# Kernel tuning notes

Measured on AMD Instinct MI355X. Metric: run time of the kernel, lower is better.

Reference implementation:

```python
"""Hybrid post-norm (DeepNorm) decoder layer with parallel head groups.

Each layer runs three sub-layers. Each one reads the current residual stream, which the
previous LayerNorm has already normalised, and updates it as x <- LN(alpha*x + f(x)).
  1. Hybrid token mixer. One combined input projection D -> [pool | lru_x | lru_gate] feeds
     two parallel head groups, each half of the mixing width:
       A: multi-scale causal pooling, 4 channel groups with trailing windows 2/4/8/16
          (cumulative-sum form), mean minus token, per-group linear map, per-channel scale.
       B: Griffin recurrent branch. Width-4 causal depthwise conv, then RG-LRU
          (block-diagonal gates, associative scan), multiplied by a GeLU gate branch.
     The head-group outputs are concatenated and passed through one output projection.
  2. 4-head cross-attention from every position into 256 fixed memory tokens.
  3. Squared-ReLU MLP (hidden 4*D).
Inputs:  x (BATCH, SEQ, D_MODEL), mem (BATCH, 256, D_MODEL), per-layer params stacked on a DEPTH axis.
Output:  (BATCH, SEQ, D_MODEL).
"""
import jax, jax.numpy as jnp
from jax import lax

D_MODEL = 2048
BATCH = 4
SEQ = 4096
DEPTH = 1

MIX_WIDTH = D_MODEL
POOL_WIDTH = MIX_WIDTH // 2
LRU_WIDTH = MIX_WIDTH - POOL_WIDTH
POOL_WINDOWS = (2, 4, 8, 16)
N_POOL_GROUPS = len(POOL_WINDOWS)
POOL_GROUP = POOL_WIDTH // N_POOL_GROUPS
LRU_HEADS = 8
LRU_HEAD_DIM = LRU_WIDTH // LRU_HEADS
CONV_WIDTH = 4
LRU_C = 8.0
N_MEM = 256
XATTN_HEADS = 4
XATTN_HEAD_DIM = D_MODEL // XATTN_HEADS
D_FF = 4 * D_MODEL
LN_EPS = 1e-5
DEEPNORM_ALPHA = (2.0 * DEPTH) ** 0.25
DEEPNORM_BETA = (8.0 * DEPTH) ** -0.25


def layer_norm(x, g, b):
    xf = x.astype(jnp.float32)
    mu = jnp.mean(xf, axis=-1, keepdims=True)
    var = jnp.mean(jnp.square(xf - mu), axis=-1, keepdims=True)
    y = (xf - mu) * lax.rsqrt(var + LN_EPS)
    return (y * g.astype(jnp.float32) + b.astype(jnp.float32)).astype(x.dtype)


def multiscale_pool(u, w_pool, b_pool, pool_scale):
    B, S, _ = u.shape
    uf = u.astype(jnp.float32).reshape(B, S, N_POOL_GROUPS, POOL_GROUP)
    csum = jnp.cumsum(uf, axis=1)
    t = jnp.arange(S)
    means = []
    for g, w in enumerate(POOL_WINDOWS):
        c = csum[:, :, g]
        c_prev = jnp.pad(c, ((0, 0), (w, 0), (0, 0)))[:, :S]
        cnt = jnp.minimum(t + 1, w).astype(jnp.float32)[None, :, None]
        means.append((c - c_prev) / cnt)
    mixed = (jnp.stack(means, axis=2) - uf).astype(u.dtype)
    y = jnp.einsum('bsgc,gcd->bsgd', mixed, w_pool) + b_pool
    return y.reshape(B, S, POOL_WIDTH) * pool_scale


def causal_depthwise_conv(x, w, b):
    S = x.shape[1]
    xp = jnp.pad(x, ((0, 0), (CONV_WIDTH - 1, 0), (0, 0)))
    y = xp[:, 0:S] * w[0]
    for k in range(1, CONV_WIDTH):
        y = y + xp[:, k:k + S] * w[k]
    return y + b


def rg_lru(x, w_a, b_a, w_x, b_x, lam):
    B, S, _ = x.shape
    xh = x.reshape(B, S, LRU_HEADS, LRU_HEAD_DIM)
    r = jax.nn.sigmoid(jnp.einsum('bshi,hij->bshj', xh, w_a) + b_a).reshape(B, S, LRU_WIDTH)
    i = jax.nn.sigmoid(jnp.einsum('bshi,hij->bshj', xh, w_x) + b_x).reshape(B, S, LRU_WIDTH)
    log_a = -LRU_C * r.astype(jnp.float32) * jax.nn.softplus(-lam.astype(jnp.float32))
    a = jnp.exp(log_a)
    mult = jnp.sqrt(-jnp.expm1(2.0 * log_a))
    mult = jnp.where((jnp.arange(S) == 0)[None, :, None], 1.0, mult)
    bterm = mult * (i * x).astype(jnp.float32)

    def combine(lhs, rhs):
        a1, b1 = lhs
        a2, b2 = rhs
        return a1 * a2, a2 * b1 + b2

    _, h = lax.associative_scan(combine, (a, bterm), axis=1)
    return h.astype(x.dtype)


def hybrid_mixer(x, w_in, conv_w, conv_b, w_a, b_a, w_x, b_x, lam,
                 w_pool, b_pool, pool_scale, w_out):
    proj = x @ w_in
    u_pool = proj[..., :POOL_WIDTH]
    u_lru = proj[..., POOL_WIDTH:POOL_WIDTH + LRU_WIDTH]
    u_gate = proj[..., POOL_WIDTH + LRU_WIDTH:]
    y_pool = multiscale_pool(u_pool, w_pool, b_pool, pool_scale)
    h = rg_lru(causal_depthwise_conv(u_lru, conv_w, conv_b), w_a, b_a, w_x, b_x, lam)
    y_lru = h * jax.nn.gelu(u_gate)
    return jnp.concatenate([y_pool, y_lru], axis=-1) @ w_out


def memory_cross_attention(x, mem, w_q, w_k, w_v, w_o):
    B, S, _ = x.shape
    M = mem.shape[1]
    q = (x @ w_q).reshape(B, S, XATTN_HEADS, XATTN_HEAD_DIM)
    k = (mem @ w_k).reshape(B, M, XATTN_HEADS, XATTN_HEAD_DIM)
    v = (mem @ w_v).reshape(B, M, XATTN_HEADS, XATTN_HEAD_DIM)
    s = jnp.einsum('bqhd,bmhd->bhqm', q, k).astype(jnp.float32) * (XATTN_HEAD_DIM ** -0.5)
    p = jax.nn.softmax(s, axis=-1).astype(v.dtype)
    o = jnp.einsum('bhqm,bmhd->bqhd', p, v).reshape(B, S, D_MODEL)
    return o @ w_o


def squared_relu_mlp(x, w1, w2):
    return jnp.square(jax.nn.relu(x @ w1)) @ w2


def setup_inputs(seed: int = 0) -> dict:
    key = jax.random.key(seed)
    ks = jax.random.split(key, 32)
    f32 = jnp.float32

    def nrm(k, shape, scale):
        return jax.random.normal(k, shape, f32) * scale

    L = DEPTH
    u = jax.random.uniform(ks[10], (L, LRU_WIDTH), f32, 0.9, 0.999)
    s = u ** (1.0 / LRU_C)
    lam = jnp.log(s) - jnp.log1p(-s)
    return {
        "x": nrm(ks[0], (BATCH, SEQ, D_MODEL), 1.0),
        "mem": nrm(ks[1], (BATCH, N_MEM, D_MODEL), 1.0),
        "w_in": nrm(ks[2], (L, D_MODEL, POOL_WIDTH + 2 * LRU_WIDTH), D_MODEL ** -0.5),
        "conv_w": nrm(ks[3], (L, CONV_WIDTH, LRU_WIDTH), CONV_WIDTH ** -0.5),
        "conv_b": nrm(ks[4], (L, LRU_WIDTH), 0.01),
        "w_a": nrm(ks[5], (L, LRU_HEADS, LRU_HEAD_DIM, LRU_HEAD_DIM), LRU_HEAD_DIM ** -0.5),
        "b_a": nrm(ks[6], (L, LRU_HEADS, LRU_HEAD_DIM), 0.01),
        "w_x": nrm(ks[7], (L, LRU_HEADS, LRU_HEAD_DIM, LRU_HEAD_DIM), LRU_HEAD_DIM ** -0.5),
        "b_x": nrm(ks[8], (L, LRU_HEADS, LRU_HEAD_DIM), 0.01),
        "lru_lambda": lam,
        "w_pool": nrm(ks[11], (L, N_POOL_GROUPS, POOL_GROUP, POOL_GROUP), POOL_GROUP ** -0.5),
        "b_pool": nrm(ks[12], (L, N_POOL_GROUPS, POOL_GROUP), 0.01),
        "pool_scale": 1.0 + nrm(ks[13], (L, POOL_WIDTH), 0.1),
        "w_out": nrm(ks[14], (L, MIX_WIDTH, D_MODEL), MIX_WIDTH ** -0.5 * DEEPNORM_BETA),
        "ln1_g": 1.0 + nrm(ks[15], (L, D_MODEL), 0.05),
        "ln1_b": nrm(ks[16], (L, D_MODEL), 0.01),
        "w_q": nrm(ks[17], (L, D_MODEL, D_MODEL), D_MODEL ** -0.5),
        "w_k": nrm(ks[18], (L, D_MODEL, D_MODEL), D_MODEL ** -0.5),
        "w_v": nrm(ks[19], (L, D_MODEL, D_MODEL), D_MODEL ** -0.5 * DEEPNORM_BETA),
        "w_o": nrm(ks[20], (L, D_MODEL, D_MODEL), D_MODEL ** -0.5 * DEEPNORM_BETA),
        "ln2_g": 1.0 + nrm(ks[21], (L, D_MODEL), 0.05),
        "ln2_b": nrm(ks[22], (L, D_MODEL), 0.01),
        "w_ff1": nrm(ks[23], (L, D_MODEL, D_FF), D_MODEL ** -0.5 * DEEPNORM_BETA),
        "w_ff2": nrm(ks[24], (L, D_FF, D_MODEL), D_FF ** -0.5 * DEEPNORM_BETA),
        "ln3_g": 1.0 + nrm(ks[25], (L, D_MODEL), 0.05),
        "ln3_b": nrm(ks[26], (L, D_MODEL), 0.01),
    }


def reference(x, mem, w_in, conv_w, conv_b, w_a, b_a, w_x, b_x, lru_lambda,
              w_pool, b_pool, pool_scale, w_out, ln1_g, ln1_b,
              w_q, w_k, w_v, w_o, ln2_g, ln2_b, w_ff1, w_ff2, ln3_g, ln3_b):
    for l in range(DEPTH):
        y = hybrid_mixer(x, w_in[l], conv_w[l], conv_b[l], w_a[l], b_a[l], w_x[l], b_x[l],
                         lru_lambda[l], w_pool[l], b_pool[l], pool_scale[l], w_out[l])
        x = layer_norm(DEEPNORM_ALPHA * x + y, ln1_g[l], ln1_b[l])
        y = memory_cross_attention(x, mem, w_q[l], w_k[l], w_v[l], w_o[l])
        x = layer_norm(DEEPNORM_ALPHA * x + y, ln2_g[l], ln2_b[l])
        y = squared_relu_mlp(x, w_ff1[l], w_ff2[l])
        x = layer_norm(DEEPNORM_ALPHA * x + y, ln3_g[l], ln3_b[l])
    return x
```

## Files before the change

### kernel.hip

```cpp
#include <hip/hip_runtime.h>
#include <hip/hip_cooperative_groups.h>
#include <cstdio>
#include <cstdint>
namespace cg = cooperative_groups;

#ifndef PROBE_DUP_MASK
#define PROBE_DUP_MASK 0
#endif
#ifndef PROBE_LN
#define PROBE_LN 0
#endif
#ifndef PROBE_PREFIX
#define PROBE_PREFIX -1
#endif
#ifndef MK_N_LAUNCHES
#define MK_N_LAUNCHES 1
#endif

#define LAS __attribute__((address_space(3)))
typedef unsigned short bf16_t;
typedef short bf16x8 __attribute__((ext_vector_type(8)));
typedef float f32x4 __attribute__((ext_vector_type(4)));
typedef float f32x2 __attribute__((ext_vector_type(2)));
typedef unsigned u32x4 __attribute__((ext_vector_type(4)));
typedef unsigned u32x2 __attribute__((ext_vector_type(2)));
typedef _Float16 f16x2 __attribute__((ext_vector_type(2)));

constexpr int T = 16384, SEQ = 4096, D = 2048, NPROJ = 3072, DFF = 8192, NMEMROWS = 1024;
constexpr float LN_EPS = 1e-5f;
constexpr float ALPHA = 1.189207115002721f;

constexpr size_t MiB = 1u << 20;
constexpr size_t WS_CTL = 0, CTL_BYTES = 1 * MiB;
constexpr size_t WS_WFF1 = 2 * MiB, WS_WFF2 = 34 * MiB, WS_WIN = 66 * MiB, WS_WOUT = 78 * MiB, WS_WQ = 86 * MiB, WS_WK = 94 * MiB, WS_WV = 102 * MiB, WS_WO = 110 * MiB;
constexpr size_t WS_Y3 = 66 * MiB;
constexpr size_t WS_WPOOL = 118 * MiB, WS_WAX = 118 * MiB + 512 * 1024;
constexpr size_t WS_MEMB = 119 * MiB, WS_KB = 123 * MiB, WS_VT = 127 * MiB;
constexpr size_t WS_XB = 131 * MiB;
constexpr size_t WS_BF = 131 * MiB;
constexpr size_t WS_PROJ = 195 * MiB;
constexpr size_t WS_Q = 195 * MiB;
constexpr size_t WS_PB = 259 * MiB;
constexpr size_t WS_A2 = 291 * MiB;
constexpr size_t WS_SUM = 291 * MiB;
constexpr size_t WS_O = 291 * MiB;
constexpr size_t WS_MIX = 355 * MiB;
constexpr size_t WS_AF = 419 * MiB;
constexpr size_t WS_H = 195 * MiB;
constexpr size_t WS_END = 483 * MiB;

constexpr int LDS_BYTES = 147456;
constexpr int LDS_X = 131072;
constexpr int LDS_BARST = 131072 + 8192;

__device__ __forceinline__ unsigned cvt_pk_bf16(float lo, float hi) { unsigned r; asm volatile("v_cvt_pk_bf16_f32 %0, %1, %2" : "=v"(r) : "v"(lo), "v"(hi)); return r; }
__device__ __forceinline__ float bf_lo(unsigned w) { return __uint_as_float(w << 16); }
__device__ __forceinline__ float bf_hi(unsigned w) { return __uint_as_float(w & 0xffff0000u); }
__device__ __forceinline__ float bf2f(bf16_t b) { return __uint_as_float(((unsigned)b) << 16); }
__device__ __forceinline__ bf16_t f2bf(float f) { unsigned u = __float_as_uint(f); return (bf16_t)((u + 0x7fffu + ((u >> 16) & 1u)) >> 16); }
__device__ __forceinline__ float wave_sum(float v) {
#pragma unroll
    for (int o = 1; o < 64; o <<= 1) v += __shfl_xor(v, o);
    return v;
}
__device__ __forceinline__ unsigned pk_f16(float lo, float hi) { f16x2 v; v.x = (_Float16)lo; v.y = (_Float16)hi; return __builtin_bit_cast(unsigned, v); }
__device__ __forceinline__ float h_lo(unsigned w) { return (float)__builtin_bit_cast(f16x2, w).x; }
// ... 16 lines not shown

struct GSched {
    const bf16_t* A; const bf16_t* Bt;
    long ga1, ga0, gb1, gb0; int gdiv;
    int lda, ldb, nMg, nVM, nN, nwg, G, c;
    __device__ __forceinline__ void init(const bf16_t* A_, int lda_, const bf16_t* Bt_, int ldb_, int nG, int nMg_, int nN_, int G_, int c_) {
        A = A_; Bt = Bt_; lda = lda_; ldb = ldb_; nMg = nMg_; nVM = nG * nMg_; nN = nN_; nwg = nVM * nN_; G = G_; c = c_;
        ga1 = ga0 = gb1 = gb0 = 0; gdiv = 1;
    }
    __device__ __forceinline__ bool next(int i, Unit& u) const {
        const long L = (long)i * G + c; if (L >= nwg) return false;
        int wgid = (int)L; { const int q = nwg / NXCD, r = nwg % NXCD, xcd = wgid % NXCD, off = wgid / NXCD; wgid = (xcd < r ? xcd * (q + 1) : r * (q + 1) + (xcd - r) * q) + off; }
        const int nig = WGM * nN, gid = wgid / nig, fm = gid * WGM, gsz = (nVM - fm) < WGM ? (nVM - fm) : WGM;
        const int vm = fm + ((wgid % nig) % gsz); u.pn = (wgid % nig) / gsz; u.g = vm / nMg; u.pm = vm % nMg; return true;
    }
    __device__ __forceinline__ const char* a_ptr(const Unit& u) const { return (const char*)(A + (long)(u.g / gdiv) * ga1 + (long)(u.g % gdiv) * ga0 + (long)u.pm * BM * lda); }
    __device__ __forceinline__ const char* b_ptr(const Unit& u) const { return (const char*)(Bt + (long)(u.g / gdiv) * gb1 + (long)(u.g % gdiv) * gb0 + (long)u.pn * BM * ldb); }
};

struct EpiBf16 {
    static constexpr bool PERM = true;
    bf16_t* O; int ldc; long go1, go0; int gdiv; int act;
    __device__ __forceinline__ void operator()(f32x4 (&acc)[2][2][4][2], const Unit& u, int wr, int wc, int fr, int fq, LAS unsigned char*) const {
        bf16_t* base = O + (long)(u.g / gdiv) * go1 + (long)(u.g % gdiv) * go0 + ((size_t)u.pm * BM + wr * 64 + fr) * ldc + u.pn * BM + wc * 32 + 8 * fq;
#pragma unroll
        for (int ai = 0; ai < 2; ++ai)
#pragma unroll
            for (int m = 0; m < 4; ++m) { bf16_t* rowp = base + (size_t)(ai * HALF + m * 16) * ldc;
#pragma unroll
                for (int bj = 0; bj < 2; ++bj) { f32x4 v0 = acc[ai][bj][m][0], v1 = acc[ai][bj][m][1];
                    if (act == 1) {
#pragma unroll
                        for (int j = 0; j < 4; ++j) { const float a0 = fmaxf(v0[j], 0.f), a1 = fmaxf(v1[j], 0.f); v0[j] = a0 * a0; v1[j] = a1 * a1; } }
                    u32x4 w; w.x = cvt_pk_bf16(v0[0], v0[1]); w.y = cvt_pk_bf16(v0[2], v0[3]); w.z = cvt_pk_bf16(v1[0], v1[1]); w.w = cvt_pk_bf16(v1[2], v1[3]);
                    *(u32x4*)(rowp + bj * HALF) = w; } }
    }
};
struct EpiPool {
    static constexpr bool PERM = true;
    bf16_t* O; const float* bias; const float* scale;
    __device__ __forceinline__ void operator()(f32x4 (&acc)[2][2][4][2], const Unit& u, int wr, int wc, int fr, int fq, LAS unsigned char*) const {
        const int col0 = u.g * 256 + wc * 32 + 8 * fq;
        bf16_t* base = O + ((size_t)u.pm * BM + wr * 64 + fr) * D + col0;
        f32x4 bv[2][2], sv[2][2];
#pragma unroll
        for (int bj = 0; bj < 2; ++bj)
#pragma unroll
            for (int n = 0; n < 2; ++n) { bv[bj][n] = *(const f32x4*)(bias + col0 + bj * HALF + 4 * n); sv[bj][n] = *(const f32x4*)(scale + col0 + bj * HALF + 4 * n); }
#pragma unroll
        for (int ai = 0; ai < 2; ++ai)
#pragma unroll
            for (int m = 0; m < 4; ++m) { bf16_t* rowp = base + (size_t)(ai * HALF + m * 16) * D;
#pragma unroll
                for (int bj = 0; bj < 2; ++bj) { const f32x4 v0 = (acc[ai][bj][m][0] + bv[bj][0]) * sv[bj][0], v1 = (acc[ai][bj][m][1] + bv[bj][1]) * sv[bj][1];
                    u32x4 w; w.x = cvt_pk_bf16(v0[0], v0[1]); w.y = cvt_pk_bf16(v0[2], v0[3]); w.z = cvt_pk_bf16(v1[0], v1[1]); w.w = cvt_pk_bf16(v1[2], v1[3]);
                    *(u32x4*)(rowp + bj * HALF) = w; } }
    }
};
struct EpiLru {
    static constexpr bool PERM = true;
    const bf16_t* A2; const float* b_a; const float* b_x; const float* lam; unsigned short* AH; unsigned short* BH;
    __device__ __forceinline__ void operator()(f32x4 (&acc)[2][2][4][2], const Unit& u, int wr, int wc, int fr, int fq, LAS unsigned char*) const {
        const int ch0 = u.g * 128 + wc * 32 + 8 * fq;
        f32x4 ba[2], bx[2], nsp[2];
#pragma unroll
        for (int n = 0; n < 2; ++n) { ba[n] = *(const f32x4*)(b_a + ch0 + 4 * n); bx[n] = *(const f32x4*)(b_x + ch0 + 4 * n); const f32x4 l = *(const f32x4*)(lam + ch0 + 4 * n);
// ... 164 lines not shown
        E(acc, cur, wr, wc, fr, fq, lds);
        if (!has_next) break;
#pragma unroll
        for (int a = 0; a < 2; ++a)
#pragma unroll
            for (int b = 0; b < 2; ++b)
#pragma unroll
                for (int m = 0; m < 4; ++m)
#pragma unroll
                    for (int n = 0; n < 2; ++n) acc[a][b][m][n] = (f32x4){0.f, 0.f, 0.f, 0.f};
        cur = nxt; cA = nA; cB = nB; ++ui;
        if constexpr (ALIGN_EPI) { if (wr == 1) PG8_BAR; }
    }
    PG8_WAIT_V(0);
    if constexpr (!ALIGN_EPI) { if (wr == 0) PG8_BAR; }
    PG8_BAR;
#undef PG8_SA
#undef PG8_SB
#undef PG8_STAGE
#undef PG8_LDA
#undef PG8_LDB
#undef PG8_MMA
#undef PG8_WAIT_V
#undef PG8_WAIT_L
#undef PG8_BAR
#undef PG8_SCHED
}
}

#ifndef PG8_SP2
#define PG8_SP2 true
#endif

struct TDesc { const float* W; bf16_t* WT; int K, N, row_off, item; };
__device__ __forceinline__ void p0_item_load(const TDesc& d, f32x4 (&v)[16], int lane) {
    const int nblk = d.N / 64, kb = d.item / nblk, nb = d.item % nblk, k0 = 64 * kb, n0 = 64 * nb;
    const int nn = (lane & 15) * 4;
#pragma unroll
    for (int i = 0; i < 16; ++i) { const int kk = 4 * i + (lane >> 4); v[i] = __builtin_nontemporal_load((const f32x4*)(d.W + (size_t)(k0 + kk) * d.N + n0 + nn)); }
}
__device__ __forceinline__ void p0_item_store(const TDesc& d, const f32x4 (&v)[16], LAS float* scr, int lane) {
    const int nblk = d.N / 64, kb = d.item / nblk, nb = d.item % nblk, k0 = 64 * kb, n0 = 64 * nb;
    const int nn = (lane & 15) * 4;
#pragma unroll
    for (int i = 0; i < 16; ++i) { const int kk = 4 * i + (lane >> 4); LAS float* q = scr + kk * 65 + nn; q[0] = v[i][0]; q[1] = v[i][1]; q[2] = v[i][2]; q[3] = v[i][3]; }
    asm volatile("s_waitcnt lgkmcnt(0)" ::: "memory");
    const int c = lane & 7;
#pragma unroll
    for (int j = 0; j < 8; ++j) { const int n = (lane >> 3) + 8 * j; const LAS float* sp = scr + (8 * c) * 65 + n;
        u32x4 o; o.x = cvt_pk_bf16(sp[0 * 65], sp[1 * 65]); o.y = cvt_pk_bf16(sp[2 * 65], sp[3 * 65]); o.z = cvt_pk_bf16(sp[4 * 65], sp[5 * 65]); o.w = cvt_pk_bf16(sp[6 * 65], sp[7 * 65]);
        *(u32x4*)(d.WT + (size_t)(d.row_off + n0 + n) * d.K + k0 + 8 * c) = o; }
    asm volatile("s_waitcnt lgkmcnt(0)" ::: "memory");
}

template <bool RBF>
__device__ __forceinline__ void ln_rows(const void* Rv, const bf16_t* Y, float* O, const float* g, const float* b, bf16_t* XBo, int gw, int NGW, int lane) {
    for (int row = gw; row < T; row += NGW) {
        const bf16_t* yr = Y + (size_t)row * D + 4 * lane;
        f32x4 v[8]; float s = 0.f;
#pragma unroll
        for (int j = 0; j < 8; ++j) {
            f32x4 r;
            if constexpr (RBF) { const u32x2 rw = *(const u32x2*)((const bf16_t*)Rv + (size_t)row * D + 4 * lane + 256 * j); r[0] = bf_lo(rw.x); r[1] = bf_hi(rw.x); r[2] = bf_lo(rw.y); r[3] = bf_hi(rw.y); }
            else r = __builtin_nontemporal_load((const f32x4*)((const float*)Rv + (size_t)row * D + 4 * lane + 256 * j));
            const u32x2 y = *(const u32x2*)(yr + 256 * j);
            v[j][0] = r[0] * ALPHA + bf_lo(y.x); v[j][1] = r[1] * ALPHA + bf_hi(y.x); v[j][2] = r[2] * ALPHA + bf_lo(y.y); v[j][3] = r[3] * ALPHA + bf_hi(y.y);
            s += (v[j][0] + v[j][1]) + (v[j][2] + v[j][3]); }
        const float mean = wave_sum(s) * (1.0f / D); float s2 = 0.f;
#pragma unroll
        for (int j = 0; j < 8; ++j) { v[j] = v[j] - mean; s2 += (v[j][0] * v[j][0] + v[j][1] * v[j][1]) + (v[j][2] * v[j][2] + v[j][3] * v[j][3]); }
        const float rstd = 1.0f / sqrtf(wave_sum(s2) * (1.0f / D) + LN_EPS);
#pragma unroll
        for (int j = 0; j < 8; ++j) { const f32x4 g4 = *(const f32x4*)(g + 4 * lane + 256 * j), b4 = *(const f32x4*)(b + 4 * lane + 256 * j);
            const f32x4 y = v[j] * rstd * g4 + b4;
            if (O) __builtin_nontemporal_store(y, (f32x4*)(O + (size_t)row * D + 4 * lane + 256 * j));
            if (XBo) { u32x2 w; w.x = cvt_pk_bf16(y[0], y[1]); w.y = cvt_pk_bf16(y[2], y[3]); *(u32x2*)(XBo + (size_t)row * D + 4 * lane + 256 * j) = w; } }
    }
}

#define XB_TMO      128
#define XB_XCNT(j)  (256  + 64 * (j))
#define XB_XSUB(j)  (1280 + 64 * (j))
#define XB_XGEN(j)  (2304 + 64 * (j))
#define XB_TOP      3328
#define XB_TOPGEN   3392
#define XCD_BAR_WORDS 3456
#define XB_SPIN_CAP (1u << 18)
// ... 40 lines not shown
            else XB_SPIN(xb_ld(&bar[XB_TOPGEN]) == tg, bar);
            __builtin_amdgcn_fence(__ATOMIC_ACQUIRE, "agent");
            xb_add(&bar[XB_XGEN(b.x)], 1u);
            asm volatile("s_waitcnt vmcnt(0)" ::: "memory");
        } else {
            XB_SPIN(xb_ld(&bar[XB_XGEN(b.x)]) == gen, bar);
            __builtin_amdgcn_fence(__ATOMIC_ACQUIRE, "agent");
            asm volatile("s_waitcnt vmcnt(0)" ::: "memory");
        }
    }
    __syncthreads();
}

struct Args { const float* in[26]; float* out; unsigned char* ws; int ph_lo, ph_hi; };
constexpr int N_PHASES = 15;

__global__ void __launch_bounds__(512, 2) fwd_mega(Args args) {
    extern __shared__ __attribute__((aligned(16))) unsigned char lds_raw[];
    LAS unsigned char* lds = (LAS unsigned char*)lds_raw;
    const int G = gridDim.x, bid = blockIdx.x;
    const int NGW = G * 8; const long NGT = (long)G * 512;
#define PHASE_IDS() int tid = threadIdx.x; asm volatile("" : "+v"(tid)); const int lane = tid & 63, wave = __builtin_amdgcn_readfirstlane(tid >> 6); \
    const int gw = bid * 8 + wave; const long gt = (long)bid * 512 + tid; (void)lane; (void)gw; (void)gt;
    unsigned char* ws = args.ws;
    const float* x = args.in[0]; const float* mem = args.in[1];
    bf16_t* WIN = (bf16_t*)(ws + WS_WIN); bf16_t* WOUT = (bf16_t*)(ws + WS_WOUT); bf16_t* WQ = (bf16_t*)(ws + WS_WQ); bf16_t* WK = (bf16_t*)(ws + WS_WK);
    bf16_t* WV = (bf16_t*)(ws + WS_WV); bf16_t* WO = (bf16_t*)(ws + WS_WO); bf16_t* WFF1 = (bf16_t*)(ws + WS_WFF1); bf16_t* WFF2 = (bf16_t*)(ws + WS_WFF2);
    bf16_t* WPOOL = (bf16_t*)(ws + WS_WPOOL); bf16_t* WAX = (bf16_t*)(ws + WS_WAX);
    bf16_t* MEMB = (bf16_t*)(ws + WS_MEMB); bf16_t* KB = (bf16_t*)(ws + WS_KB); bf16_t* VT = (bf16_t*)(ws + WS_VT);
    bf16_t* XB = (bf16_t*)(ws + WS_XB); unsigned short* BH = (unsigned short*)(ws + WS_BF); bf16_t* PROJ = (bf16_t*)(ws + WS_PROJ); bf16_t* Y3 = (bf16_t*)(ws + WS_Y3); bf16_t* QB = (bf16_t*)(ws + WS_Q); bf16_t* YB = (bf16_t*)(ws + WS_Q);
    bf16_t* PB = (bf16_t*)(ws + WS_PB); bf16_t* A2 = (bf16_t*)(ws + WS_A2); float* SUMP = (float*)(ws + WS_SUM); float* SUMH = SUMP + 4 * 64 * 1024;
    bf16_t* OB = (bf16_t*)(ws + WS_O); bf16_t* MIX = (bf16_t*)(ws + WS_MIX); unsigned short* AH = (unsigned short*)(ws + WS_AF); bf16_t* HB = (bf16_t*)(ws + WS_H);
    float* out = args.out;
    const int lo = args.ph_lo, hi = args.ph_hi;
#define IN(k) (lo <= (k) && (k) < hi)
#define SEAM(k) do { if (IN(k) && IN((k) + 1)) { xcd_barrier(bar); } } while (0)
    volatile LAS unsigned* bst = (volatile LAS unsigned*)(lds + LDS_BARST);
    if (threadIdx.x < 4) bst[threadIdx.x] = 0u;
    __syncthreads();
    XcdBarrier bar = xcd_barrier_post((unsigned*)(ws + WS_CTL) + 4096, bst);
    if (lo < -1) cg::this_grid().sync();

    if (IN(0)) for (int rep_ = 0; rep_ <= ((PROBE_DUP_MASK >> 0) & 1); ++rep_) {
        PHASE_IDS();
        LAS float* scr = (LAS float*)(lds + wave * 16640);
        constexpr int I_IN = 32 * 48, I_SQ = 32 * 32, I_F1 = 32 * 128, I_F2 = 128 * 32, I_POOL = 4 * 16, I_AX = 16 * 4;
        constexpr int NIT = I_IN + 5 * I_SQ + I_F1 + I_F2 + I_POOL + I_AX;
#define P0_RESOLVE(it_, d_) do { int r = (it_); \
            if (r < I_F1) { d_ = TDesc{args.in[22], WFF1, D, DFF, 0, r}; break; } r -= I_F1; \
            if (r < I_F2) { d_ = TDesc{args.in[23], WFF2, DFF, D, 0, r}; break; } r -= I_F2; \
            if (r < I_IN) { d_ = TDesc{args.in[2], WIN, D, NPROJ, 0, r}; break; } r -= I_IN; \
            if (r < I_SQ) { d_ = TDesc{args.in[13], WOUT, D, D, 0, r}; break; } r -= I_SQ; \
            if (r < I_SQ) { d_ = TDesc{args.in[16], WQ, D, D, 0, r}; break; } r -= I_SQ; \
            if (r < I_SQ) { d_ = TDesc{args.in[17], WK, D, D, 0, r}; break; } r -= I_SQ; \
            if (r < I_SQ) { d_ = TDesc{args.in[18], WV, D, D, 0, r}; break; } r -= I_SQ; \
            if (r < I_SQ) { d_ = TDesc{args.in[19], WO, D, D, 0, r}; break; } r -= I_SQ; \
            if (r < I_POOL) { const int g = r >> 4; d_ = TDesc{args.in[10] + (size_t)g * 65536, WPOOL + (size_t)g * 65536, 256, 256, 0, r & 15}; break; } r -= I_POOL; \
            { const int mtx = r >> 2, h = mtx >> 1, which = mtx & 1;       \
              d_ = TDesc{args.in[which ? 7 : 5] + (size_t)h * 16384, WAX + (size_t)h * 32768, 128, 128, which * 128, r & 3}; } } while (0)
        if (gw < NIT) {
            TDesc dc, dn; f32x4 vc[16], vn[16];
            P0_RESOLVE(gw, dc); p0_item_load(dc, vc, lane);
            for (int it = gw;;) {
                const int itn = it + NGW; const bool has_next = itn < NIT;
                if (has_next) { P0_RESOLVE(itn, dn); p0_item_load(dn, vn, lane); }
                p0_item_store(dc, vc, scr, lane);
                if (!has_next) break;
                dc = dn; it = itn;
#pragma unroll
                for (int i = 0; i < 16; ++i) vc[i] = vn[i];
            }
        }
#undef P0_RESOLVE
#pragma unroll 4
        for (long i = gt; i < (long)T * D / 8; i += NGT) { const f32x4 a = __builtin_nontemporal_load((const f32x4*)(x + i * 8)), b = __builtin_nontemporal_load((const f32x4*)(x + i * 8 + 4));
            u32x4 w; w.x = cvt_pk_bf16(a[0], a[1]); w.y = cvt_pk_bf16(a[2], a[3]); w.z = cvt_pk_bf16(b[0], b[1]); w.w = cvt_pk_bf16(b[2], b[3]); *(u32x4*)(XB + i * 8) = w; }
        for (long i = gt; i < (long)NMEMROWS * D / 8; i += NGT) { const f32x4 a = *(const f32x4*)(mem + i * 8), b = *(const f32x4*)(mem + i * 8 + 4);
            u32x4 w; w.x = cvt_pk_bf16(a[0], a[1]); w.y = cvt_pk_bf16(a[2], a[3]); w.z = cvt_pk_bf16(b[0], b[1]); w.w = cvt_pk_bf16(b[2], b[3]); *(u32x4*)(MEMB + i * 8) = w; }
        __syncthreads();
    }
    SEAM(0);

    if (IN(1)) for (int rep_ = 0; rep_ <= ((PROBE_DUP_MASK >> 1) & 1); ++rep_) {
        { pg8::GSched S; S.init(XB, D, WIN, D, 1, 64, 12, G, bid); pg8::EpiBf16 E{PROJ, NPROJ, 0, 0, 1, 0};
          pg8::gemm_phase<pg8::EpiBf16, pg8::GSched, true, PG8_SP2>(lds, D, S, E); }
    }
    SEAM(1);

    if (IN(2)) for (int rep_ = 0; rep_ <= ((PROBE_DUP_MASK >> 2) & 1); ++rep_) {
        PHASE_IDS();
        const float* conv_w = args.in[3]; const float* conv_b = args.in[4];
        for (long it = gt; it < (long)(T / 32) * 256; it += NGT) {
            const int chunk = (int)(it & 255), r0 = (int)(it >> 8) * 32, pos0 = r0 & (SEQ - 1);
            if (chunk < 128) {
                const int g = chunk >> 5, w = 2 << g;
                const bf16_t* p = PROJ + (size_t)r0 * NPROJ + chunk * 8;
                float s[8];
#pragma unroll
                for (int j = 0; j < 8; ++j) s[j] = 0.f;
// ... 86 lines not shown
            const bf16_t* pg = PROJ + r0 * NPROJ + 2048 + 2 * c2; bf16_t* po = MIX + r0 * D + 1024 + 2 * c2;
#pragma unroll 8
            for (int t = 0; t < 64; ++t) { const unsigned dw = *(const unsigned*)(pa + (size_t)t * 1024), bw = *(const unsigned*)(pb + (size_t)t * 1024), gw2 = *(const unsigned*)(pg + (size_t)t * NPROJ);
                h0 = (1.0f - h_lo(dw)) * h0 + h_lo(bw); h1 = (1.0f - h_hi(dw)) * h1 + h_hi(bw);
                *(unsigned*)(po + (size_t)t * D) = cvt_pk_bf16(h0 * gelu_tanh(bf_lo(gw2)), h1 * gelu_tanh(bf_hi(gw2))); }
        }
    }
    SEAM(5);

    if (IN(6)) for (int rep_ = 0; rep_ <= ((PROBE_DUP_MASK >> 6) & 1); ++rep_) {
        pg8::GSched S; S.init(MIX, D, WOUT, D, 1, 64, 8, G, bid); pg8::EpiBf16 E{YB, D, 0, 0, 1, 0};
        pg8::gemm_phase<pg8::EpiBf16, pg8::GSched, true, PG8_SP2>(lds, D, S, E);
    }
    SEAM(6);
    if (IN(7)) for (int rep_ = 0; rep_ <= ((PROBE_DUP_MASK >> 7) & 1); ++rep_) { PHASE_IDS(); ln_rows<false>(x, YB, nullptr, args.in[14], args.in[15], XB, gw, NGW, lane); }
    SEAM(7);
    if (IN(8)) for (int rep_ = 0; rep_ <= ((PROBE_DUP_MASK >> 8) & 1); ++rep_) {
        pg8::GSched S; S.init(XB, D, WQ, D, 1, 64, 8, G, bid); pg8::EpiBf16 E{QB, D, 0, 0, 1, 0};
        pg8::gemm_phase<pg8::EpiBf16, pg8::GSched, true, PG8_SP2>(lds, D, S, E);
    }
    SEAM(8);
    if (IN(9)) for (int rep_ = 0; rep_ <= ((PROBE_DUP_MASK >> 9) & 1); ++rep_) {
        pg8::GSched S; S.init(QB, D, KB, D, 16, 16, 1, G, bid); S.gdiv = 4; S.ga1 = (long)SEQ * D; S.ga0 = 512; S.gb1 = 256L * D; S.gb0 = 512;
        pg8::EpiSoftmax E{PB, 0.04419417382415922f * 1.4426950408889634f};
        pg8::gemm_phase<pg8::EpiSoftmax, pg8::GSched, true, PG8_SP2>(lds, 512, S, E);
    }
    SEAM(9);
    if (IN(10)) for (int rep_ = 0; rep_ <= ((PROBE_DUP_MASK >> 10) & 1); ++rep_) {
        pg8::GSched S; S.init(PB, 256, VT, NMEMROWS, 16, 16, 2, G, bid); S.gdiv = 4; S.ga1 = 4L * SEQ * 256; S.ga0 = (long)SEQ * 256; S.gb1 = 256; S.gb0 = 512L * NMEMROWS;
        pg8::EpiBf16 E{OB, D, (long)SEQ * D, 512, 4, 0};
        pg8::gemm_phase<pg8::EpiBf16, pg8::GSched, true, PG8_SP2>(lds, 256, S, E);
    }
    SEAM(10);
    if (IN(11)) for (int rep_ = 0; rep_ <= ((PROBE_DUP_MASK >> 11) & 1); ++rep_) {
        pg8::GSched S; S.init(OB, D, WO, D, 1, 64, 8, G, bid); pg8::EpiBf16 E{YB, D, 0, 0, 1, 0};
        pg8::gemm_phase<pg8::EpiBf16, pg8::GSched, true, PG8_SP2>(lds, D, S, E);
    }
    SEAM(11);
    if (IN(12)) for (int rep_ = 0; rep_ <= ((PROBE_DUP_MASK >> 12) & 1); ++rep_) { PHASE_IDS(); ln_rows<true>(XB, YB, nullptr, args.in[20], args.in[21], XB, gw, NGW, lane); }
    SEAM(12);
    constexpr size_t CH_ROWS = T / 2;
    if (IN(13)) {
        { pg8::GSched S; S.init(XB, D, WFF1, D, 1, 32, 32, G, bid); pg8::EpiBf16 E{HB, DFF, 0, 0, 1, 1};
          pg8::gemm_phase<pg8::EpiBf16, pg8::GSched, true, PG8_SP2>(lds, D, S, E); }
        xcd_barrier(bar);
        { pg8::GSched S; S.init(HB, DFF, WFF2, DFF, 1, 32, 8, G, bid); pg8::EpiBf16 E{Y3, D, 0, 0, 1, 0};
          pg8::gemm_phase<pg8::EpiBf16, pg8::GSched, true, PG8_SP2>(lds, DFF, S, E); }
        { pg8::GSched S; S.init(XB + CH_ROWS * D, D, WFF1, D, 1, 32, 32, G, bid); pg8::EpiBf16 E{HB + CH_ROWS * DFF, DFF, 0, 0, 1, 1};
          pg8::gemm_phase<pg8::EpiBf16, pg8::GSched, true, PG8_SP2>(lds, D, S, E); }
    }
    SEAM(13);
    if (IN(14)) {
        pg8::GSched S; S.init(HB + CH_ROWS * DFF, DFF, WFF2, DFF, 1, 32, 8, G, bid); pg8::EpiBf16 E{Y3 + CH_ROWS * D, D, 0, 0, 1, 0};
        pg8::gemm_phase<pg8::EpiBf16, pg8::GSched, true, PG8_SP2>(lds, DFF, S, E);
    }
    SEAM(14);
    if (IN(15)) for (int rep_ = 0; rep_ <= ((PROBE_DUP_MASK >> 15) & 1); ++rep_) { PHASE_IDS(); ln_rows<true>(XB, Y3, out, args.in[24], args.in[25], nullptr, gw, NGW, lane); }
#undef IN
#undef SEAM
}

extern "C" void kernel_launch(void* const* d_in, const int* in_sizes, int n_in, void* d_out, int out_size, void* d_ws, size_t ws_size, hipStream_t stream) {
    static int grid = 0;
    if (grid == 0) {
        if (n_in != 26 || out_size != T * D || ws_size < WS_END) { fprintf(stderr, "kernel_launch: unexpected shapes (n_in %d out %d ws %zu)\n", n_in, out_size, ws_size); grid = -1; return; }
        int dev = 0, cus = 0, per_cu = 0;
        (void)hipGetDevice(&dev);
        (void)hipDeviceGetAttribute(&cus, hipDeviceAttributeMultiprocessorCount, dev);
        if (hipFuncSetAttribute((const void*)fwd_mega, hipFuncAttributeMaxDynamicSharedMemorySize, LDS_BYTES) != hipSuccess) { fprintf(stderr, "kernel_launch: hipFuncSetAttribute failed\n"); grid = -1; return; }
        if (hipOccupancyMaxActiveBlocksPerMultiprocessor(&per_cu, (const void*)fwd_mega, 512, LDS_BYTES) != hipSuccess || per_cu < 1) { fprintf(stderr, "kernel_launch: occupancy query says %d\n", per_cu); grid = -1; return; }
        grid = cus;
        if (grid % 8 != 0 || grid > 1024) { fprintf(stderr, "kernel_launch: unexpected CU count %d\n", cus); }
    }
    if (grid < 0) return;
    if (hipMemsetAsync((char*)d_ws + WS_CTL, 0, 64 * 1024, stream) != hipSuccess) { fprintf(stderr, "kernel_launch: memset failed\n"); return; }
    Args a{};
    for (int i = 0; i < 26; ++i) a.in[i] = (const float*)d_in[i];
    a.out = (float*)d_out; a.ws = (unsigned char*)d_ws;
#if MK_N_LAUNCHES == 1
#if PROBE_PREFIX >= 0
    { a.ph_lo = 0; a.ph_hi = PROBE_PREFIX + 1; void* kargs0[] = {&a};
      (void)hipLaunchCooperativeKernel((const void*)fwd_mega, dim3(grid), dim3(512), kargs0, LDS_BYTES, stream);
      (void)hipMemsetAsync((char*)d_ws + WS_CTL, 0, 64 * 1024, stream); }
#endif
    a.ph_lo = 0; a.ph_hi = N_PHASES + 1;
    void* kargs[] = {&a};
    hipError_t e = hipLaunchCooperativeKernel((const void*)fwd_mega, dim3(grid), dim3(512), kargs, LDS_BYTES, stream);
    if (e != hipSuccess) fprintf(stderr, "kernel_launch: cooperative launch failed: %s (grid %d)\n", hipGetErrorString(e), grid);
#else
    for (int p = 0; p <= N_PHASES; ++p) { a.ph_lo = p; a.ph_hi = p + 1; hipLaunchKernelGGL(fwd_mega, dim3(grid), dim3(512), LDS_BYTES, stream, a); }
#endif
}
```

Baseline: 1.828 ms.

## Fold LayerNorm-2 into WO residual epilogue and FF1 weight prescaling

Removes the separate LayerNorm pass after cross-attention. The WO GEMM epilogue now writes the un-normalised residual (alpha*x + y) in place and accumulates per-row sum and sum-of-squares through atomics. The LN gain is folded into the transposed FF1 weights during weight preprocessing, along with per-column correction terms c1 and c2, so the FF1 epilogue applies mean and rstd algebraically. The final LN pass rebuilds the LN2 output from the stored stats. This saves a full read and write sweep over the activations and one grid barrier. In exchange it adds atomics, uses one-pass variance that can lose precision, and makes the final LN do extra reads.

New measurement: 1.795 ms. About the same (-1.8%).

```diff
diff --git a/kernel.hip b/kernel.hip
--- a/kernel.hip
+++ b/kernel.hip
@@ -32,6 +32,7 @@
 
 constexpr size_t MiB = 1u << 20;
 constexpr size_t WS_CTL = 0, CTL_BYTES = 1 * MiB;
+constexpr size_t CTL_C1 = 64 * 1024, CTL_C2 = 96 * 1024, CTL_STATS2 = 128 * 1024, CTL_ZERO = 256 * 1024;
 constexpr size_t WS_WFF1 = 2 * MiB, WS_WFF2 = 34 * MiB, WS_WIN = 66 * MiB, WS_WOUT = 78 * MiB, WS_WQ = 86 * MiB, WS_WK = 94 * MiB, WS_WV = 102 * MiB, WS_WO = 110 * MiB;
 constexpr size_t WS_Y3 = 66 * MiB;
 constexpr size_t WS_WPOOL = 118 * MiB, WS_WAX = 118 * MiB + 512 * 1024;
@@ -114,6 +115,64 @@
                     if (act == 1) {
 #pragma unroll
                         for (int j = 0; j < 4; ++j) { const float a0 = fmaxf(v0[j], 0.f), a1 = fmaxf(v1[j], 0.f); v0[j] = a0 * a0; v1[j] = a1 * a1; } }
+                    u32x4 w; w.x = cvt_pk_bf16(v0[0], v0[1]); w.y = cvt_pk_bf16(v0[2], v0[3]); w.z = cvt_pk_bf16(v1[0], v1[1]); w.w = cvt_pk_bf16(v1[2], v1[3]);
+                    *(u32x4*)(rowp + bj * HALF) = w; } }
+    }
+};
+struct EpiResStat {
+    static constexpr bool PERM = true;
+    bf16_t* X; float* stats;
+    __device__ __forceinline__ void operator()(f32x4 (&acc)[2][2][4][2], const Unit& u, int wr, int wc, int fr, int fq, LAS unsigned char*) const {
+        bf16_t* base = X + ((size_t)u.pm * BM + wr * 64 + fr) * D + u.pn * BM + wc * 32 + 8 * fq;
+        u32x4 xr[2][4][2];
+#pragma unroll
+        for (int ai = 0; ai < 2; ++ai)
+#pragma unroll
+            for (int m = 0; m < 4; ++m)
+#pragma unroll
+                for (int bj = 0; bj < 2; ++bj) xr[ai][m][bj] = *(const u32x4*)(base + (size_t)(ai * HALF + m * 16) * D + bj * HALF);
+#pragma unroll
+        for (int ai = 0; ai < 2; ++ai)
+#pragma unroll
+            for (int m = 0; m < 4; ++m) { float s = 0.f, q = 0.f;
+#pragma unroll
+                for (int bj = 0; bj < 2; ++bj) { const u32x4 x = xr[ai][m][bj]; const f32x4 a0 = acc[ai][bj][m][0], a1 = acc[ai][bj][m][1];
+                    u32x4 w; w.x = cvt_pk_bf16(bf_lo(x.x) * ALPHA + a0[0], bf_hi(x.x) * ALPHA + a0[1]); w.y = cvt_pk_bf16(bf_lo(x.y) * ALPHA + a0[2], bf_hi(x.y) * ALPHA + a0[3]);
+                    w.z = cvt_pk_bf16(bf_lo(x.z) * ALPHA + a1[0], bf_hi(x.z) * ALPHA + a1[1]); w.w = cvt_pk_bf16(bf_lo(x.w) * ALPHA + a1[2], bf_hi(x.w) * ALPHA + a1[3]);
+                    const float z[8] = {bf_lo(w.x), bf_hi(w.x), bf_lo(w.y), bf_hi(w.y), bf_lo(w.z), bf_hi(w.z), bf_lo(w.w), bf_hi(w.w)};
+#pragma unroll
+                    for (int e = 0; e < 8; ++e) { s += z[e]; q += z[e] * z[e]; }
+                    *(u32x4*)(base + (size_t)(ai * HALF + m * 16) * D + bj * HALF) = w; }
+                s += __shfl_xor(s, 16); s += __shfl_xor(s, 32); q += __shfl_xor(q, 16); q += __shfl_xor(q, 32);
+                if (fq == 0) { float* st = stats + 2 * ((size_t)u.pm * BM + ai * HALF + wr * 64 + m * 16 + fr);
+                    __hip_atomic_fetch_add(st, s, __ATOMIC_RELAXED, __HIP_MEMORY_SCOPE_AGENT); __hip_atomic_fetch_add(st + 1, q, __ATOMIC_RELAXED, __HIP_MEMORY_SCOPE_AGENT); } }
+    }
+};
+struct EpiFF1 {
+    static constexpr bool PERM = true;
+    bf16_t* O; const float* stats; const float* c1; const float* c2; int row0;
+    __device__ __forceinline__ void operator()(f32x4 (&acc)[2][2][4][2], const Unit& u, int wr, int wc, int fr, int fq, LAS unsigned char*) const {
+        const int col0 = u.pn * BM + wc * 32 + 8 * fq;
+        bf16_t* base = O + ((size_t)u.pm * BM + wr * 64 + fr) * DFF + col0;
+        f32x4 c1v[2][2], c2v[2][2];
+#pragma unroll
+        for (int bj = 0; bj < 2; ++bj)
+#pragma unroll
+            for (int n = 0; n < 2; ++n) { c1v[bj][n] = *(const f32x4*)(c1 + col0 + bj * HALF + 4 * n); c2v[bj][n] = *(const f32x4*)(c2 + col0 + bj * HALF + 4 * n); }
+        f32x2 st[2][4];
+#pragma unroll
+        for (int ai = 0; ai < 2; ++ai)
+#pragma unroll
+            for (int m = 0; m < 4; ++m) st[ai][m] = *(const f32x2*)(stats + 2 * ((size_t)row0 + (size_t)u.pm * BM + ai * HALF + wr * 64 + m * 16 + fr));
+#pragma unroll
+        for (int ai = 0; ai < 2; ++ai)
+#pragma unroll
+            for (int m = 0; m < 4; ++m) { bf16_t* rowp = base + (size_t)(ai * HALF + m * 16) * DFF;
+                const float mean = st[ai][m].x * (1.0f / D); const float var = fmaxf(st[ai][m].y * (1.0f / D) - mean * mean, 0.f); const float rstd = 1.0f / sqrtf(var + LN_EPS);
+#pragma unroll
+                for (int bj = 0; bj < 2; ++bj) { f32x4 v0 = (acc[ai][bj][m][0] - c1v[bj][0] * mean) * rstd + c2v[bj][0], v1 = (acc[ai][bj][m][1] - c1v[bj][1] * mean) * rstd + c2v[bj][1];
+#pragma unroll
+                    for (int j = 0; j < 4; ++j) { const float a0 = fmaxf(v0[j], 0.f), a1 = fmaxf(v1[j], 0.f); v0[j] = a0 * a0; v1[j] = a1 * a1; }
                     u32x4 w; w.x = cvt_pk_bf16(v0[0], v0[1]); w.y = cvt_pk_bf16(v0[2], v0[3]); w.z = cvt_pk_bf16(v1[0], v1[1]); w.w = cvt_pk_bf16(v1[2], v1[3]);
                     *(u32x4*)(rowp + bj * HALF) = w; } }
     }
@@ -344,27 +403,61 @@
 #define PG8_SP2 true
 #endif
 
-struct TDesc { const float* W; bf16_t* WT; int K, N, row_off, item; };
+struct TDesc { const float* W; bf16_t* WT; int K, N, row_off, item, scaled; };
 __device__ __forceinline__ void p0_item_load(const TDesc& d, f32x4 (&v)[16], int lane) {
     const int nblk = d.N / 64, kb = d.item / nblk, nb = d.item % nblk, k0 = 64 * kb, n0 = 64 * nb;
     const int nn = (lane & 15) * 4;
 #pragma unroll
     for (int i = 0; i < 16; ++i) { const int kk = 4 * i + (lane >> 4); v[i] = __builtin_nontemporal_load((const f32x4*)(d.W + (size_t)(k0 + kk) * d.N + n0 + nn)); }
 }
-__device__ __forceinline__ void p0_item_store(const TDesc& d, const f32x4 (&v)[16], LAS float* scr, int lane) {
+__device__ __forceinline__ void p0_item_store(const TDesc& d, const f32x4 (&v)[16], LAS float* scr, int lane, const float* gs, const float* bs, float* c1, float* c2) {
     const int nblk = d.N / 64, kb = d.item / nblk, nb = d.item % nblk, k0 = 64 * kb, n0 = 64 * nb;
     const int nn = (lane & 15) * 4;
 #pragma unroll
     for (int i = 0; i < 16; ++i) { const int kk = 4 * i + (lane >> 4); LAS float* q = scr + kk * 65 + nn; q[0] = v[i][0]; q[1] = v[i][1]; q[2] = v[i][2]; q[3] = v[i][3]; }
     asm volatile("s_waitcnt lgkmcnt(0)" ::: "memory");
     const int c = lane & 7;
-#pragma unroll
-    for (int j = 0; j < 8; ++j) { const int n = (lane >> 3) + 8 * j; const LAS float* sp = scr + (8 * c) * 65 + n;
-        u32x4 o; o.x = cvt_pk_bf16(sp[0 * 65], sp[1 * 65]); o.y = cvt_pk_bf16(sp[2 * 65], sp[3 * 65]); o.z = cvt_pk_bf16(sp[4 * 65], sp[5 * 65]); o.w = cvt_pk_bf16(sp[6 * 65], sp[7 * 65]);
-        *(u32x4*)(d.WT + (size_t)(d.row_off + n0 + n) * d.K + k0 + 8 * c) = o; }
+    if (d.scaled) {
+        const f32x4 ga = *(const f32x4*)(gs + k0 + 8 * c), gb = *(const f32x4*)(gs + k0 + 8 * c + 4), ba = *(const f32x4*)(bs + k0 + 8 * c), bb = *(const f32x4*)(bs + k0 + 8 * c + 4);
+#pragma unroll
+        for (int j = 0; j < 8; ++j) { const int n = (lane >> 3) + 8 * j; const LAS float* sp = scr + (8 * c) * 65 + n;
+            const float w0 = sp[0 * 65], w1 = sp[1 * 65], w2 = sp[2 * 65], w3 = sp[3 * 65], w4 = sp[4 * 65], w5 = sp[5 * 65], w6 = sp[6 * 65], w7 = sp[7 * 65];
+            u32x4 o; o.x = cvt_pk_bf16(w0 * ga[0], w1 * ga[1]); o.y = cvt_pk_bf16(w2 * ga[2], w3 * ga[3]); o.z = cvt_pk_bf16(w4 * gb[0], w5 * gb[1]); o.w = cvt_pk_bf16(w6 * gb[2], w7 * gb[3]);
+            float s1 = ((bf_lo(o.x) + bf_hi(o.x)) + (bf_lo(o.y) + bf_hi(o.y))) + ((bf_lo(o.z) + bf_hi(o.z)) + (bf_lo(o.w) + bf_hi(o.w)));
+            float s2 = ((w0 * ba[0] + w1 * ba[1]) + (w2 * ba[2] + w3 * ba[3])) + ((w4 * bb[0] + w5 * bb[1]) + (w6 * bb[2] + w7 * bb[3]));
+            s1 += __shfl_xor(s1, 1); s1 += __shfl_xor(s1, 2); s1 += __shfl_xor(s1, 4); s2 += __shfl_xor(s2, 1); s2 += __shfl_xor(s2, 2); s2 += __shfl_xor(s2, 4);
+            if (c == 0) { __hip_atomic_fetch_add(c1 + n0 + n, s1, __ATOMIC_RELAXED, __HIP_MEMORY_SCOPE_AGENT); __hip_atomic_fetch_add(c2 + n0 + n, s2, __ATOMIC_RELAXED, __HIP_MEMORY_SCOPE_AGENT); }
+            *(u32x4*)(d.WT + (size_t)(d.row_off + n0 + n) * d.K + k0 + 8 * c) = o; }
+    } else {
+#pragma unroll
+        for (int j = 0; j < 8; ++j) { const int n = (lane >> 3) + 8 * j; const LAS float* sp = scr + (8 * c) * 65 + n;
+            u32x4 o; o.x = cvt_pk_bf16(sp[0 * 65], sp[1 * 65]); o.y = cvt_pk_bf16(sp[2 * 65], sp[3 * 65]); o.z = cvt_pk_bf16(sp[4 * 65], sp[5 * 65]); o.w = cvt_pk_bf16(sp[6 * 65], sp[7 * 65]);
+            *(u32x4*)(d.WT + (size_t)(d.row_off + n0 + n) * d.K + k0 + 8 * c) = o; }
+    }
     asm volatile("s_waitcnt lgkmcnt(0)" ::: "memory");
 }
 
+__device__ __forceinline__ void ln_rows_folded(const bf16_t* Z, const float* stats, const float* g2, const float* b2, const bf16_t* Y, float* O, const float* g, const float* b, int gw, int NGW, int lane) {
+    for (int row = gw; row < T; row += NGW) {
+        const f32x2 st = *(const f32x2*)(stats + 2 * (size_t)row);
+        const float mean2 = st.x * (1.0f / D); const float rstd2 = 1.0f / sqrtf(fmaxf(st.y * (1.0f / D) - mean2 * mean2, 0.f) + LN_EPS);
+        f32x4 v[8]; float s = 0.f;
+#pragma unroll
+        for (int j = 0; j < 8; ++j) {
+            const u32x2 zw = *(const u32x2*)(Z + (size_t)row * D + 4 * lane + 256 * j); const u32x2 y = *(const u32x2*)(Y + (size_t)row * D + 4 * lane + 256 * j);
+            const f32x4 g4 = *(const f32x4*)(g2 + 4 * lane + 256 * j), b4 = *(const f32x4*)(b2 + 4 * lane + 256 * j);
+            const f32x4 z = {bf_lo(zw.x), bf_hi(zw.x), bf_lo(zw.y), bf_hi(zw.y)}; const f32x4 yy = {bf_lo(y.x), bf_hi(y.x), bf_lo(y.y), bf_hi(y.y)};
+            v[j] = ((z - mean2) * rstd2 * g4 + b4) * ALPHA + yy;
+            s += (v[j][0] + v[j][1]) + (v[j][2] + v[j][3]); }
+        const float mean = wave_sum(s) * (1.0f / D); float s2 = 0.f;
+#pragma unroll
+        for (int j = 0; j < 8; ++j) { v[j] = v[j] - mean; s2 += (v[j][0] * v[j][0] + v[j][1] * v[j][1]) + (v[j][2] * v[j][2] + v[j][3] * v[j][3]); }
+        const float rstd = 1.0f / sqrtf(wave_sum(s2) * (1.0f / D) + LN_EPS);
+#pragma unroll
+        for (int j = 0; j < 8; ++j) { const f32x4 g4 = *(const f32x4*)(g + 4 * lane + 256 * j), b4 = *(const f32x4*)(b + 4 * lane + 256 * j);
+            __builtin_nontemporal_store(v[j] * rstd * g4 + b4, (f32x4*)(O + (size_t)row * D + 4 * lane + 256 * j)); }
+    }
+}
 template <bool RBF>
 __device__ __forceinline__ void ln_rows(const void* Rv, const bf16_t* Y, float* O, const float* g, const float* b, bf16_t* XBo, int gw, int NGW, int lane) {
     for (int row = gw; row < T; row += NGW) {
@@ -471,6 +564,7 @@
     bf16_t* PB = (bf16_t*)(ws + WS_PB); bf16_t* A2 = (bf16_t*)(ws + WS_A2); float* SUMP = (float*)(ws + WS_SUM); float* SUMH = SUMP + 4 * 64 * 1024;
     bf16_t* OB = (bf16_t*)(ws + WS_O); bf16_t* MIX = (bf16_t*)(ws + WS_MIX); unsigned short* AH = (unsigned short*)(ws + WS_AF); bf16_t* HB = (bf16_t*)(ws + WS_H);
     float* out = args.out;
+    float* C1 = (float*)(ws + WS_CTL + CTL_C1); float* C2 = (float*)(ws + WS_CTL + CTL_C2); float* STATS2 = (float*)(ws + WS_CTL + CTL_STATS2);
     const int lo = args.ph_lo, hi = args.ph_hi;
 #define IN(k) (lo <= (k) && (k) < hi)
 #define SEAM(k) do { if (IN(k) && IN((k) + 1)) { xcd_barrier(bar); } } while (0)
@@ -486,24 +580,24 @@
         constexpr int I_IN = 32 * 48, I_SQ = 32 * 32, I_F1 = 32 * 128, I_F2 = 128 * 32, I_POOL = 4 * 16, I_AX = 16 * 4;
         constexpr int NIT = I_IN + 5 * I_SQ + I_F1 + I_F2 + I_POOL + I_AX;
 #define P0_RESOLVE(it_, d_) do { int r = (it_); \
-            if (r < I_F1) { d_ = TDesc{args.in[22], WFF1, D, DFF, 0, r}; break; } r -= I_F1; \
-            if (r < I_F2) { d_ = TDesc{args.in[23], WFF2, DFF, D, 0, r}; break; } r -= I_F2; \
-            if (r < I_IN) { d_ = TDesc{args.in[2], WIN, D, NPROJ, 0, r}; break; } r -= I_IN; \
-            if (r < I_SQ) { d_ = TDesc{args.in[13], WOUT, D, D, 0, r}; break; } r -= I_SQ; \
-            if (r < I_SQ) { d_ = TDesc{args.in[16], WQ, D, D, 0, r}; break; } r -= I_SQ; \
-            if (r < I_SQ) { d_ = TDesc{args.in[17], WK, D, D, 0, r}; break; } r -= I_SQ; \
-            if (r < I_SQ) { d_ = TDesc{args.in[18], WV, D, D, 0, r}; break; } r -= I_SQ; \
-            if (r < I_SQ) { d_ = TDesc{args.in[19], WO, D, D, 0, r}; break; } r -= I_SQ; \
-            if (r < I_POOL) { const int g = r >> 4; d_ = TDesc{args.in[10] + (size_t)g * 65536, WPOOL + (size_t)g * 65536, 256, 256, 0, r & 15}; break; } r -= I_POOL; \
+            if (r < I_F1) { d_ = TDesc{args.in[22], WFF1, D, DFF, 0, r, 1}; break; } r -= I_F1; \
+            if (r < I_F2) { d_ = TDesc{args.in[23], WFF2, DFF, D, 0, r, 0}; break; } r -= I_F2; \
+            if (r < I_IN) { d_ = TDesc{args.in[2], WIN, D, NPROJ, 0, r, 0}; break; } r -= I_IN; \
+            if (r < I_SQ) { d_ = TDesc{args.in[13], WOUT, D, D, 0, r, 0}; break; } r -= I_SQ; \
+            if (r < I_SQ) { d_ = TDesc{args.in[16], WQ, D, D, 0, r, 0}; break; } r -= I_SQ; \
+            if (r < I_SQ) { d_ = TDesc{args.in[17], WK, D, D, 0, r, 0}; break; } r -= I_SQ; \
+            if (r < I_SQ) { d_ = TDesc{args.in[18], WV, D, D, 0, r, 0}; break; } r -= I_SQ; \
+            if (r < I_SQ) { d_ = TDesc{args.in[19], WO, D, D, 0, r, 0}; break; } r -= I_SQ; \
+            if (r < I_POOL) { const int g = r >> 4; d_ = TDesc{args.in[10] + (size_t)g * 65536, WPOOL + (size_t)g * 65536, 256, 256, 0, r & 15, 0}; break; } r -= I_POOL; \
             { const int mtx = r >> 2, h = mtx >> 1, which = mtx & 1;       \
-              d_ = TDesc{args.in[which ? 7 : 5] + (size_t)h * 16384, WAX + (size_t)h * 32768, 128, 128, which * 128, r & 3}; } } while (0)
+              d_ = TDesc{args.in[which ? 7 : 5] + (size_t)h * 16384, WAX + (size_t)h * 32768, 128, 128, which * 128, r & 3, 0}; } } while (0)
         if (gw < NIT) {
             TDesc dc, dn; f32x4 vc[16], vn[16];
             P0_RESOLVE(gw, dc); p0_item_load(dc, vc, lane);
             for (int it = gw;;) {
                 const int itn = it + NGW; const bool has_next = itn < NIT;
                 if (has_next) { P0_RESOLVE(itn, dn); p0_item_load(dn, vn, lane); }
-                p0_item_store(dc, vc, scr, lane);
+                p0_item_store(dc, vc, scr, lane, args.in[20], args.in[21], C1, C2);
                 if (!has_next) break;
                 dc = dn; it = itn;
 #pragma unroll
@@ -656,22 +750,20 @@
         pg8::gemm_phase<pg8::EpiBf16, pg8::GSched, true, PG8_SP2>(lds, 256, S, E);
     }
     SEAM(10);
-    if (IN(11)) for (int rep_ = 0; rep_ <= ((PROBE_DUP_MASK >> 11) & 1); ++rep_) {
-        pg8::GSched S; S.init(OB, D, WO, D, 1, 64, 8, G, bid); pg8::EpiBf16 E{YB, D, 0, 0, 1, 0};
-        pg8::gemm_phase<pg8::EpiBf16, pg8::GSched, true, PG8_SP2>(lds, D, S, E);
+    if (IN(11)) {
+        pg8::GSched S; S.init(OB, D, WO, D, 1, 64, 8, G, bid); pg8::EpiResStat E{XB, STATS2};
+        pg8::gemm_phase<pg8::EpiResStat, pg8::GSched, true, PG8_SP2>(lds, D, S, E);
     }
     SEAM(11);
-    if (IN(12)) for (int rep_ = 0; rep_ <= ((PROBE_DUP_MASK >> 12) & 1); ++rep_) { PHASE_IDS(); ln_rows<true>(XB, YB, nullptr, args.in[20], args.in[21], XB, gw, NGW, lane); }
-    SEAM(12);
     constexpr size_t CH_ROWS = T / 2;
     if (IN(13)) {
-        { pg8::GSched S; S.init(XB, D, WFF1, D, 1, 32, 32, G, bid); pg8::EpiBf16 E{HB, DFF, 0, 0, 1, 1};
-          pg8::gemm_phase<pg8::EpiBf16, pg8::GSched, true, PG8_SP2>(lds, D, S, E); }
+        { pg8::GSched S; S.init(XB, D, WFF1, D, 1, 32, 32, G, bid); pg8::EpiFF1 E{HB, STATS2, C1, C2, 0};
+          pg8::gemm_phase<pg8::EpiFF1, pg8::GSched, true, PG8_SP2>(lds, D, S, E); }
         xcd_barrier(bar);
         { pg8::GSched S; S.init(HB, DFF, WFF2, DFF, 1, 32, 8, G, bid); pg8::EpiBf16 E{Y3, D, 0, 0, 1, 0};
           pg8::gemm_phase<pg8::EpiBf16, pg8::GSched, true, PG8_SP2>(lds, DFF, S, E); }
-        { pg8::GSched S; S.init(XB + CH_ROWS * D, D, WFF1, D, 1, 32, 32, G, bid); pg8::EpiBf16 E{HB + CH_ROWS * DFF, DFF, 0, 0, 1, 1};
-          pg8::gemm_phase<pg8::EpiBf16, pg8::GSched, true, PG8_SP2>(lds, D, S, E); }
+        { pg8::GSched S; S.init(XB + CH_ROWS * D, D, WFF1, D, 1, 32, 32, G, bid); pg8::EpiFF1 E{HB + CH_ROWS * DFF, STATS2, C1, C2, (int)CH_ROWS};
+          pg8::gemm_phase<pg8::EpiFF1, pg8::GSched, true, PG8_SP2>(lds, D, S, E); }
     }
     SEAM(13);
     if (IN(14)) {
@@ -679,7 +771,7 @@
         pg8::gemm_phase<pg8::EpiBf16, pg8::GSched, true, PG8_SP2>(lds, DFF, S, E);
     }
     SEAM(14);
-    if (IN(15)) for (int rep_ = 0; rep_ <= ((PROBE_DUP_MASK >> 15) & 1); ++rep_) { PHASE_IDS(); ln_rows<true>(XB, Y3, out, args.in[24], args.in[25], nullptr, gw, NGW, lane); }
+    if (IN(15)) for (int rep_ = 0; rep_ <= ((PROBE_DUP_MASK >> 15) & 1); ++rep_) { PHASE_IDS(); ln_rows_folded(XB, STATS2, args.in[20], args.in[21], Y3, out, args.in[24], args.in[25], gw, NGW, lane); }
 #undef IN
 #undef SEAM
 }
@@ -697,7 +789,7 @@
         if (grid % 8 != 0 || grid > 1024) { fprintf(stderr, "kernel_launch: unexpected CU count %d\n", cus); }
     }
     if (grid < 0) return;
-    if (hipMemsetAsync((char*)d_ws + WS_CTL, 0, 64 * 1024, stream) != hipSuccess) { fprintf(stderr, "kernel_launch: memset failed\n"); return; }
+    if (hipMemsetAsync((char*)d_ws + WS_CTL, 0, CTL_ZERO, stream) != hipSuccess) { fprintf(stderr, "kernel_launch: memset failed\n"); return; }
     Args a{};
     for (int i = 0; i < 26; ++i) a.in[i] = (const float*)d_in[i];
     a.out = (float*)d_out; a.ws = (unsigned char*)d_ws;
@@ -705,7 +797,7 @@
 #if PROBE_PREFIX >= 0
     { a.ph_lo = 0; a.ph_hi = PROBE_PREFIX + 1; void* kargs0[] = {&a};
       (void)hipLaunchCooperativeKernel((const void*)fwd_mega, dim3(grid), dim3(512), kargs0, LDS_BYTES, stream);
-      (void)hipMemsetAsync((char*)d_ws + WS_CTL, 0, 64 * 1024, stream); }
+      (void)hipMemsetAsync((char*)d_ws + WS_CTL, 0, CTL_ZERO, stream); }
 #endif
     a.ph_lo = 0; a.ph_hi = N_PHASES + 1;
     void* kargs[] = {&a};
```
